# Kernel tuning notes

Measured on AMD Instinct MI355X. Metric: run time of the kernel, lower is better.

The kernel has to match this reference:

```python
import jax, jax.numpy as jnp
from jax import lax

D_MODEL = 1024
BATCH = 8
SEQ = 2048
DEPTH = 2
DEC_BATCH = 128
DEC_SEQ = 1
PAST_LEN = 16384

D_POOL = D_MODEL // 2
POOL_WINDOWS = (2, 4, 8, 16)
POOL_GROUPS = len(POOL_WINDOWS)
POOL_GW = D_POOL // POOL_GROUPS
POOL_STATE = max(POOL_WINDOWS) - 1
D_RNN = D_MODEL
RNN_HEADS = 8
RNN_HD = D_RNN // RNN_HEADS
CONV_WIDTH = 4
LRU_C = 8.0
D_CHUNK = D_MODEL // 2
CHUNK = 128
CHUNK_GROUPS = 4
CHUNK_GW = D_CHUNK // CHUNK_GROUPS
N_BRANCH = 3
D_FF = 3 * D_MODEL
FFN_CONV = 3
EPS = 1e-6
IN_COLS = D_POOL + 2 * D_RNN + 2 * D_CHUNK + N_BRANCH * D_MODEL
IN_SPLITS = (D_POOL, D_POOL + D_RNN, D_POOL + 2 * D_RNN, D_POOL + 2 * D_RNN + 2 * D_CHUNK)


def rmsnorm(x, g):
    xf = x.astype(jnp.float32)
    y = xf * lax.rsqrt(jnp.mean(xf * xf, axis=-1, keepdims=True) + EPS)
    return (y * g.astype(jnp.float32)).astype(x.dtype)


def causal_dwconv(x_ext, w, b):
    c = x_ext.shape[-1]
    y = lax.conv_general_dilated(x_ext, w[:, None, :].astype(x_ext.dtype), window_strides=(1,),
                                 padding='VALID', dimension_numbers=('NWC', 'WIO', 'NWC'),
                                 feature_group_count=c)
    return y + b


def multiscale_pool(a_ext, pos, pool_w, pool_scale):
    bn, length, _ = a_ext.shape
    t = length - POOL_STATE
    af = a_ext.astype(jnp.float32)
    cs = jnp.concatenate([jnp.zeros((bn, 1, D_POOL), jnp.float32), jnp.cumsum(af, axis=1)], axis=1)
    hi = cs[:, POOL_STATE + 1:]
    lo = jnp.concatenate([cs[:, POOL_STATE + 1 - w: POOL_STATE + 1 - w + t, g * POOL_GW:(g + 1) * POOL_GW]
                          for g, w in enumerate(POOL_WINDOWS)], axis=-1)
    win = jnp.repeat(jnp.array(POOL_WINDOWS, jnp.int32), POOL_GW)
    cnt = jnp.minimum(pos[:, None] + 1, win[None, :]).astype(jnp.float32)
    d = (hi - lo) / cnt - af[:, POOL_STATE:]
    d = d.reshape(bn, t, POOL_GROUPS, POOL_GW)
    y = jnp.einsum('btgi,gij->btgj', d, pool_w.astype(jnp.float32)).reshape(bn, t, D_POOL)
    return (y * pool_scale.astype(jnp.float32)).astype(a_ext.dtype)


def block_diag(x, w, b):
    xh = x.reshape(*x.shape[:-1], RNN_HEADS, RNN_HD)
    return jnp.einsum('bthi,hij->bthj', xh, w).reshape(x.shape) + b


def _lin_combine(left, right):
    a_l, b_l = left
    a_r, b_r = right
    return a_l * a_r, a_r * b_l + b_r


def rg_lru(xc, h0, wa, ba, wx, bx, lam):
    r = jax.nn.sigmoid(block_diag(xc, wa, ba).astype(jnp.float32))
    i = jax.nn.sigmoid(block_diag(xc, wx, bx).astype(jnp.float32))
    log_a = -LRU_C * r * jax.nn.softplus(-lam.astype(jnp.float32))
    a = jnp.exp(log_a)
    b = jnp.sqrt(-jnp.expm1(2.0 * log_a)) * (i * xc.astype(jnp.float32))
    b = b.at[:, 0].add(a[:, 0] * h0.astype(jnp.float32))
    _, h = lax.associative_scan(_lin_combine, (a, b), axis=1)
    return h.astype(xc.dtype), h[:, -1].astype(xc.dtype)


def chunk_mlp(uv, vnorm_g, ws, bs):
    u, v = jnp.split(uv, 2, axis=-1)
    v = rmsnorm(v, vnorm_g)
    bn, t, _ = v.shape
    n_chunks = -(-t // CHUNK)
    tp = n_chunks * CHUNK
    vp = jnp.pad(v, ((0, 0), (0, tp - t), (0, 0))).reshape(bn, n_chunks, CHUNK, CHUNK_GROUPS, CHUNK_GW)
    mask = jnp.tril(jnp.ones((CHUNK, CHUNK), dtype=bool))
    ws_c = jnp.where(mask[None], ws, 0)
    mix = jnp.einsum('gij,bcjgd->bcigd', ws_c, vp) + jnp.swapaxes(bs, 0, 1)[:, :, None]
    mix = mix.reshape(bn, tp, D_CHUNK)[:, :t]
    return u * mix, v


def conv_ffn(xn, prefix, wg, wu, cw, cb, wd):
    g_pre = xn @ wg
    ext = jnp.concatenate([prefix.astype(g_pre.dtype), g_pre], axis=1)
    h = jax.nn.gelu(causal_dwconv(ext, cw, cb)) * (xn @ wu)
    return h @ wd, ext[:, -(FFN_CONV - 1):]


def decoder_layer(x, pos, pool_prefix, rconv_prefix, h0, ffn_prefix, lp):
    xn = rmsnorm(x, lp['norm1_g'])
    z = xn @ lp['w_in']
    a_in, b_x, b_gate, c_uv, gates = jnp.split(z, IN_SPLITS, axis=-1)
    a_ext = jnp.concatenate([pool_prefix.astype(a_in.dtype), a_in], axis=1)
    ya = multiscale_pool(a_ext, pos, lp['pool_w'], lp['pool_scale'])
    b_ext = jnp.concatenate([rconv_prefix.astype(b_x.dtype), b_x], axis=1)
    bc = causal_dwconv(b_ext, lp['rnn_conv_w'], lp['rnn_conv_b'])
    h, h_last = rg_lru(bc, h0, lp['lru_wa'], lp['lru_ba'], lp['lru_wx'], lp['lru_bx'], lp['lru_lambda'])
    yb = jax.nn.gelu(b_gate) * h
    yc, v_rows = chunk_mlp(jax.nn.gelu(c_uv), lp['chunk_vnorm_g'], lp['chunk_ws'], lp['chunk_bs'])
    ga, gb, gc = jnp.split(jax.nn.sigmoid(gates), N_BRANCH, axis=-1)
    merged = ga * (ya @ lp['w_pa']) + gb * (yb @ lp['w_pb']) + gc * (yc @ lp['w_pc'])
    x = x + merged @ lp['w_o']
    f, ffn_state = conv_ffn(rmsnorm(x, lp['norm2_g']), ffn_prefix, lp['ffn_wg'], lp['ffn_wu'],
                            lp['ffn_conv_w'], lp['ffn_conv_b'], lp['ffn_wd'])
    x = x + f
    return x, a_ext[:, -POOL_STATE:], b_ext[:, -(CONV_WIDTH - 1):], h_last, ffn_state, v_rows


def setup_inputs(seed: int = 0) -> dict:
    key = jax.random.key(seed)
    ks = jax.random.split(key, 40)
    f32 = jnp.float32

    def nrm(k, shape, scale):
        return jax.random.normal(k, shape, f32) * scale

    u = jax.random.uniform(ks[16], (DEPTH, D_RNN), f32, minval=0.9, maxval=0.999)
    s = u ** (1.0 / LRU_C)
    lam = jnp.log(s) - jnp.log1p(-s)
    return {
        'x_prompt': nrm(ks[0], (BATCH, SEQ, D_MODEL), 1.0),
        'x_sample': nrm(ks[1], (DEC_BATCH, DEC_SEQ, D_MODEL), 1.0),
        'state_pool': nrm(ks[2], (DEPTH, DEC_BATCH, POOL_STATE, D_POOL), 1.0),
        'state_rnn_conv': nrm(ks[3], (DEPTH, DEC_BATCH, CONV_WIDTH - 1, D_RNN), 1.0),
        'state_rnn_h': nrm(ks[4], (DEPTH, DEC_BATCH, D_RNN), 0.5),
        'state_ffn_conv': nrm(ks[5], (DEPTH, DEC_BATCH, FFN_CONV - 1, D_FF), 1.0),
        'norm1_g': 1.0 + nrm(ks[6], (DEPTH, D_MODEL), 0.05),
        'w_in': nrm(ks[7], (DEPTH, D_MODEL, IN_COLS), D_MODEL ** -0.5),
        'pool_w': nrm(ks[8], (DEPTH, POOL_GROUPS, POOL_GW, POOL_GW), POOL_GW ** -0.5),
        'pool_scale': 1.0 + nrm(ks[9], (DEPTH, D_POOL), 0.05),
        'rnn_conv_w': nrm(ks[10], (DEPTH, CONV_WIDTH, D_RNN), CONV_WIDTH ** -0.5),
        'rnn_conv_b': nrm(ks[11], (DEPTH, D_RNN), 0.01),
        'lru_wa': nrm(ks[12], (DEPTH, RNN_HEADS, RNN_HD, RNN_HD), RNN_HD ** -0.5),
        'lru_ba': nrm(ks[13], (DEPTH, D_RNN), 0.01),
        'lru_wx': nrm(ks[14], (DEPTH, RNN_HEADS, RNN_HD, RNN_HD), RNN_HD ** -0.5),
        'lru_bx': nrm(ks[15], (DEPTH, D_RNN), 0.01),
        'lru_lambda': lam,
        'chunk_vnorm_g': 1.0 + nrm(ks[17], (DEPTH, D_CHUNK), 0.05),
        'chunk_ws': nrm(ks[18], (DEPTH, CHUNK_GROUPS, CHUNK, CHUNK), CHUNK ** -0.5),
        'chunk_bs': 1.0 + nrm(ks[19], (DEPTH, CHUNK_GROUPS, CHUNK), 0.01),
        'w_pa': nrm(ks[20], (DEPTH, D_POOL, D_MODEL), D_POOL ** -0.5),
        'w_pb': nrm(ks[21], (DEPTH, D_RNN, D_MODEL), D_RNN ** -0.5),
        'w_pc': nrm(ks[22], (DEPTH, D_CHUNK, D_MODEL), D_CHUNK ** -0.5),
        'w_o': nrm(ks[23], (DEPTH, D_MODEL, D_MODEL), D_MODEL ** -0.5),
        'norm2_g': 1.0 + nrm(ks[24], (DEPTH, D_MODEL), 0.05),
        'ffn_wg': nrm(ks[25], (DEPTH, D_MODEL, D_FF), D_MODEL ** -0.5),
        'ffn_wu': nrm(ks[26], (DEPTH, D_MODEL, D_FF), D_MODEL ** -0.5),
        'ffn_conv_w': nrm(ks[27], (DEPTH, FFN_CONV, D_FF), FFN_CONV ** -0.5),
        'ffn_conv_b': nrm(ks[28], (DEPTH, D_FF), 0.01),
        'ffn_wd': nrm(ks[29], (DEPTH, D_FF, D_MODEL), D_FF ** -0.5),
        'final_norm_g': 1.0 + nrm(ks[30], (D_MODEL,), 0.05),
    }


def reference(x_prompt, x_sample, state_pool, state_rnn_conv, state_rnn_h, state_ffn_conv,
              norm1_g, w_in, pool_w, pool_scale, rnn_conv_w, rnn_conv_b, lru_wa, lru_ba, lru_wx, lru_bx,
              lru_lambda, chunk_vnorm_g, chunk_ws, chunk_bs, w_pa, w_pb, w_pc, w_o, norm2_g,
              ffn_wg, ffn_wu, ffn_conv_w, ffn_conv_b, ffn_wd, final_norm_g):
    bp, tp = x_prompt.shape[0], x_prompt.shape[1]
    ts = x_sample.shape[1]
    pos_p = jnp.arange(tp, dtype=jnp.int32)
    pos_s = PAST_LEN + jnp.arange(ts, dtype=jnp.int32)
    dt = x_prompt.dtype
    xp, xs = x_prompt, x_sample
    pool_p, pool_s, rc_p, rc_s, h_p, h_s, ff_p, ff_s, cv_s = [], [], [], [], [], [], [], [], []
    for l in range(DEPTH):
        lp = {'norm1_g': norm1_g[l], 'w_in': w_in[l], 'pool_w': pool_w[l], 'pool_scale': pool_scale[l],
              'rnn_conv_w': rnn_conv_w[l], 'rnn_conv_b': rnn_conv_b[l], 'lru_wa': lru_wa[l],
              'lru_ba': lru_ba[l], 'lru_wx': lru_wx[l], 'lru_bx': lru_bx[l], 'lru_lambda': lru_lambda[l],
              'chunk_vnorm_g': chunk_vnorm_g[l], 'chunk_ws': chunk_ws[l], 'chunk_bs': chunk_bs[l],
              'w_pa': w_pa[l], 'w_pb': w_pb[l], 'w_pc': w_pc[l], 'w_o': w_o[l], 'norm2_g': norm2_g[l],
              'ffn_wg': ffn_wg[l], 'ffn_wu': ffn_wu[l], 'ffn_conv_w': ffn_conv_w[l],
              'ffn_conv_b': ffn_conv_b[l], 'ffn_wd': ffn_wd[l]}
        xp, a1, b1, c1, d1, _ = decoder_layer(
            xp, pos_p, jnp.zeros((bp, POOL_STATE, D_POOL), dt), jnp.zeros((bp, CONV_WIDTH - 1, D_RNN), dt),
            jnp.zeros((bp, D_RNN), dt), jnp.zeros((bp, FFN_CONV - 1, D_FF), dt), lp)
        xs, a2, b2, c2, d2, v2 = decoder_layer(
            xs, pos_s, state_pool[l], state_rnn_conv[l], state_rnn_h[l], state_ffn_conv[l], lp)
        pool_p.append(a1); pool_s.append(a2)
        rc_p.append(b1); rc_s.append(b2)
        h_p.append(c1); h_s.append(c2)
        ff_p.append(d1); ff_s.append(d2)
        cv_s.append(v2)
    y_prompt = rmsnorm(xp, final_norm_g)
    y_sample = rmsnorm(xs, final_norm_g)
    return (y_prompt, y_sample,
            jnp.stack(pool_p), jnp.stack(pool_s),
            jnp.stack(rc_p), jnp.stack(rc_s),
            jnp.stack(h_p), jnp.stack(h_s),
            jnp.stack(ff_p), jnp.stack(ff_s),
            jnp.stack(cv_s))
```

## Files before the change

kernel.hip:

```cpp
#include <hip/hip_runtime.h>
#include <hip/hip_cooperative_groups.h>
#include <cstdio>
#include <cstdint>
namespace cg = cooperative_groups;

#define LAS __attribute__((address_space(3)))
typedef unsigned short bf16_t;
typedef short bf16x8 __attribute__((ext_vector_type(8)));
typedef float f32x4 __attribute__((ext_vector_type(4)));
typedef float f32x2 __attribute__((ext_vector_type(2)));
typedef unsigned u32x4 __attribute__((ext_vector_type(4)));
typedef unsigned u32x2 __attribute__((ext_vector_type(2)));

constexpr int DM = 1024, NB = 8, SEQ = 2048, MPR = NB * SEQ, NS = 128, MROWS = MPR + NS, MPAD = 16640, NTM = MPAD / 256;
constexpr int DPOOL = 512, DRNN = 1024, DCH = 512, DFF = 3072, INCOLS = 6656, ZC = 3584;
constexpr int NLAYER = 2, PH_PER_LAYER = 13, NPH = NLAYER * PH_PER_LAYER + 1;
constexpr size_t O_Y = 0;
constexpr size_t O_POOL_P = (size_t)MROWS * DM;
constexpr size_t O_POOL_S = O_POOL_P + (size_t)2 * NB * 15 * DPOOL;
constexpr size_t O_RC_P = O_POOL_S + (size_t)2 * NS * 15 * DPOOL;
constexpr size_t O_RC_S = O_RC_P + (size_t)2 * NB * 3 * DRNN;
constexpr size_t O_H_P = O_RC_S + (size_t)2 * NS * 3 * DRNN;
constexpr size_t O_H_S = O_H_P + (size_t)2 * NB * DRNN;
constexpr size_t O_FF_P = O_H_S + (size_t)2 * NS * DRNN;
// ... 192 lines not shown
                        if (row < MPR) { const int t = row & 2047, b = row >> 11;
                            if (pn < 2) { if (t >= 2033) o = out + O_POOL_P + ((size_t)(l * NB + b) * 15 + (t - 2033)) * DPOOL + c; }
                            else { if (t >= 2045) o = out + O_RC_P + ((size_t)(l * NB + b) * 3 + (t - 2045)) * DRNN + c; } }
                        else if (row < MROWS) { const int s = row - MPR;
                            if (pn < 2) o = out + O_POOL_S + ((size_t)(l * NS + s) * 15 + 14) * DPOOL + c;
                            else o = out + O_RC_S + ((size_t)(l * NS + s) * 3 + 2) * DRNN + c; }
                        if (o) { *(f32x4*)o = v0; *(f32x4*)(o + 4) = v1; }
                    }
                    if (act) { v0 = gelu4(v0); v1 = gelu4(v1); }
                    *(u32x4*)(base + (size_t)row * ld + c) = pack8(v0, v1);
                    asm volatile("" ::: "memory");
                }
            }
    }
    __device__ __forceinline__ void sample(int row, int col, f32x4 v) const {
        const int s = row - MPR; bf16_t* dst;
        if (col < 512) { dst = Z + (size_t)row * 512 + col; *(f32x4*)(out + O_POOL_S + ((size_t)(l * NS + s) * 15 + 14) * DPOOL + col) = v; }
        else if (col < 1536) { dst = Z + UE + (size_t)row * 1024 + (col - 512); *(f32x4*)(out + O_RC_S + ((size_t)(l * NS + s) * 3 + 2) * DRNN + (col - 512)) = v; }
        else if (col < 2560) { dst = Z + 3 * UE + (size_t)row * 1024 + (col - 1536); v = gelu4(v); }
        else if (col < 3072) { dst = Z + 5 * UE + (size_t)row * 512 + (col - 2560); v = gelu4(v); }
        else { dst = Z + 6 * UE + (size_t)row * 512 + (col - 3072); v = gelu4(v); }
        u32x2 w; w.x = pk2(v[0], v[1]); w.y = pk2(v[2], v[3]); *(u32x2*)dst = w;
    }
};
struct EpiRI {
    static constexpr bool PERM = true;
    const bf16_t* BC; bf16_t* LA; bf16_t* BV; const float* ba; const float* bx; const float* sp;
    __device__ __forceinline__ void operator()(EPI_ARGS) const {
        const int ch = u.pn * 128 + wc * 32 + 8 * fq;
#pragma unroll
        for (int n = 0; n < 2; ++n) {
            const f32x4 ba0 = *(const f32x4*)(ba + ch + 4 * n), bx0 = *(const f32x4*)(bx + ch + 4 * n), sp0 = *(const f32x4*)(sp + ch + 4 * n);
#pragma unroll
            for (int ai = 0; ai < 2; ++ai)
#pragma unroll
                for (int m = 0; m < 4; ++m) {
                    const int row = u.pm * 256 + ai * 128 + wr * 64 + m * 16 + fr;
                    const u32x2 xw = *(const u32x2*)(BC + (size_t)row * DRNN + ch + 4 * n);
                    const f32x4 xc = (f32x4){bf_lo(xw.x), bf_hi(xw.x), bf_lo(xw.y), bf_hi(xw.y)};
                    const f32x4 r0 = sigm4(acc[ai][0][m][n] + ba0), i0 = sigm4(acc[ai][1][m][n] + bx0);
                    const f32x4 la0 = r0 * sp0; f32x4 b0;
#pragma unroll
                    for (int j = 0; j < 4; ++j) { const float x = -2.f * la0[j];
                        const float em = x < 0.03f ? x * (1.f - x * (0.5f - x * (0.16666667f - x * 0.041666668f))) : 1.f - __expf(-x);
                        b0[j] = __builtin_sqrtf(em) * i0[j] * xc[j]; }
                    u32x2 wl, wb; wl.x = pk2(la0[0], la0[1]); wl.y = pk2(la0[2], la0[3]); wb.x = pk2(b0[0], b0[1]); wb.y = pk2(b0[2], b0[3]);
                    *(u32x2*)(LA + (size_t)row * DRNN + ch + 4 * n) = wl;
                    *(u32x2*)(BV + (size_t)row * DRNN + ch + 4 * n) = wb;
                    asm volatile("" ::: "memory");
                }
        }
    }
    __device__ __forceinline__ void sample2(int row, int ch, f32x4 vr, f32x4 vi) const {
        const f32x4 ba0 = *(const f32x4*)(ba + ch), bx0 = *(const f32x4*)(bx + ch), sp0 = *(const f32x4*)(sp + ch);
        const u32x2 xw = *(const u32x2*)(BC + (size_t)row * DRNN + ch);
        const f32x4 xc = (f32x4){bf_lo(xw.x), bf_hi(xw.x), bf_lo(xw.y), bf_hi(xw.y)};
        const f32x4 r0 = sigm4(vr + ba0), i0 = sigm4(vi + bx0), la0 = r0 * sp0; f32x4 b0;
#pragma unroll
        for (int j = 0; j < 4; ++j) { const float x = -2.f * la0[j];
            const float em = x < 0.03f ? x * (1.f - x * (0.5f - x * (0.16666667f - x * 0.041666668f))) : 1.f - __expf(-x);
            b0[j] = __builtin_sqrtf(em) * i0[j] * xc[j]; }
        u32x2 wl, wb; wl.x = pk2(la0[0], la0[1]); wl.y = pk2(la0[2], la0[3]); wb.x = pk2(b0[0], b0[1]); wb.y = pk2(b0[2], b0[3]);
        *(u32x2*)(LA + (size_t)row * DRNN + ch) = wl; *(u32x2*)(BV + (size_t)row * DRNN + ch) = wb;
    }
};
struct EpiG {
    static constexpr bool PERM = true;
    bf16_t* G;
    __device__ __forceinline__ void operator()(EPI_ARGS) const {
#pragma unroll
        for (int ai = 0; ai < 2; ++ai)
#pragma unroll
            for (int m = 0; m < 4; ++m) {
                const int row = u.pm * 256 + ai * 128 + wr * 64 + m * 16 + fr;
#pragma unroll
                for (int bj = 0; bj < 2; ++bj) {
                    const int c = u.pn * 256 + bj * 128 + wc * 32 + 8 * fq;
                    *(u32x4*)(G + (size_t)row * 3072 + c) = pack8(sigm4(acc[ai][bj][m][0]), sigm4(acc[ai][bj][m][1]));
                    asm volatile("" ::: "memory");
                }
            }
    }
    __device__ __forceinline__ void sample(int row, int col, f32x4 v) const {
        v = sigm4(v); u32x2 w; w.x = pk2(v[0], v[1]); w.y = pk2(v[2], v[3]); *(u32x2*)(G + (size_t)row * 3072 + col) = w;
    }
};
struct EpiP {
    static constexpr bool PERM = true;
    bf16_t* G; int goff;
    __device__ __forceinline__ void operator()(EPI_ARGS) const {
#pragma unroll
        for (int ai = 0; ai < 2; ++ai)
#pragma unroll
            for (int m = 0; m < 4; ++m) {
                const int row = u.pm * 256 + ai * 128 + wr * 64 + m * 16 + fr;
#pragma unroll
                for (int bj = 0; bj < 2; ++bj) {
                    const int c = goff + u.pn * 256 + bj * 128 + wc * 32 + 8 * fq;
                    u32x4* p = (u32x4*)(G + (size_t)row * 3072 + c);
                    const F8 gt = unpack8(*p);
                    *p = pack8(gt.a * acc[ai][bj][m][0], gt.b * acc[ai][bj][m][1]);
                    asm volatile("" ::: "memory");
                }
            }
    }
    __device__ __forceinline__ void sample(int row, int col, f32x4 v) const {
        u32x2* p = (u32x2*)(G + (size_t)row * 3072 + goff + col); const u32x2 g = *p;
        u32x2 w; w.x = pk2(bf_lo(g.x) * v[0], bf_hi(g.x) * v[1]); w.y = pk2(bf_lo(g.y) * v[2], bf_hi(g.y) * v[3]); *p = w;
    }
};
struct EpiX {
    static constexpr bool PERM = false;
    const float* xin_p; const float* xin_s; float* xout;
    __device__ __forceinline__ void operator()(EPI_ARGS) const {
#pragma unroll
        for (int ai = 0; ai < 2; ++ai)
#pragma unroll
            for (int m = 0; m < 4; ++m) {
                const int row = u.pm * 256 + ai * 128 + wr * 64 + m * 16 + fr;
                if (row < MROWS) {
                    const float* src = row < MPR ? xin_p + (size_t)row * DM : xin_s + (size_t)(row - MPR) * DM;
                    float* dst = xout + (size_t)row * DM;
#pragma unroll
                    for (int bj = 0; bj < 2; ++bj)
#pragma unroll
                        for (int n = 0; n < 2; ++n) {
                            const int c = u.pn * 256 + bj * 128 + wc * 32 + 16 * n + 4 * fq;
                            *(f32x4*)(dst + c) = *(const f32x4*)(src + c) + acc[ai][bj][m][n];
                        }
                    asm volatile("" ::: "memory");
                }
            }
    }
    __device__ __forceinline__ void sample(int row, int col, f32x4 v) const {
        *(f32x4*)(xout + (size_t)row * DM + col) = *(const f32x4*)(xin_s + (size_t)(row - MPR) * DM + col) + v;
    }
};
struct EpiGpre {
    static constexpr bool PERM = true;
    bf16_t* GP; float* out; int l;
    __device__ __forceinline__ void operator()(EPI_ARGS) const {
        const bool st = ((u.pm & 7) == 7) || u.pm == 64;
#pragma unroll
        for (int ai = 0; ai < 2; ++ai)
#pragma unroll
            for (int m = 0; m < 4; ++m) {
                const int row = u.pm * 256 + ai * 128 + wr * 64 + m * 16 + fr;
#pragma unroll
                for (int bj = 0; bj < 2; ++bj) {
                    const f32x4 v0 = acc[ai][bj][m][0], v1 = acc[ai][bj][m][1];
                    const int c = u.pn * 256 + bj * 128 + wc * 32 + 8 * fq;
                    if (st) {
                        float* o = nullptr;
                        if (row < MPR) { const int t = row & 2047, b = row >> 11; if (t >= 2046) o = out + O_FF_P + ((size_t)(l * NB + b) * 2 + (t - 2046)) * DFF + c; }
                        else if (row < MROWS) { const int s = row - MPR; o = out + O_FF_S + ((size_t)(l * NS + s) * 2 + 1) * DFF + c; }
                        if (o) { *(f32x4*)o = v0; *(f32x4*)(o + 4) = v1; }
                    }
                    *(u32x4*)(GP + (size_t)row * 3072 + c) = pack8(v0, v1);
                    asm volatile("" ::: "memory");
                }
            }
    }
    __device__ __forceinline__ void sample(int row, int col, f32x4 v) const {
        *(f32x4*)(out + O_FF_S + ((size_t)(l * NS + (row - MPR)) * 2 + 1) * DFF + col) = v;
        u32x2 w; w.x = pk2(v[0], v[1]); w.y = pk2(v[2], v[3]); *(u32x2*)(GP + (size_t)row * 3072 + col) = w;
    }
};
struct EpiH {
    static constexpr bool PERM = true;
    const bf16_t* GP; bf16_t* H; const float* cw; const float* cb; const float* st;
    __device__ __forceinline__ void operator()(EPI_ARGS) const {
#pragma unroll
        for (int bj = 0; bj < 2; ++bj) {
            const int c = u.pn * 256 + bj * 128 + wc * 32 + 8 * fq;
            const f32x4 w00 = *(const f32x4*)(cw + c), w01 = *(const f32x4*)(cw + c + 4);
            const f32x4 w10 = *(const f32x4*)(cw + DFF + c), w11 = *(const f32x4*)(cw + DFF + c + 4);
            const f32x4 w20 = *(const f32x4*)(cw + 2 * DFF + c), w21 = *(const f32x4*)(cw + 2 * DFF + c + 4);
            const f32x4 cb0 = *(const f32x4*)(cb + c), cb1 = *(const f32x4*)(cb + c + 4);
#pragma unroll
            for (int ai = 0; ai < 2; ++ai)
#pragma unroll
                for (int m = 0; m < 4; ++m) {
                    const int row = u.pm * 256 + ai * 128 + wr * 64 + m * 16 + fr;
                    const F8 g0 = unpack8(*(const u32x4*)(GP + (size_t)row * 3072 + c));
                    f32x4 s0 = cb0 + w20 * g0.a, s1 = cb1 + w21 * g0.b;
                    if (row < MPR) { const int t = row & 2047;
                        if (t >= 1) { const F8 g1 = unpack8(*(const u32x4*)(GP + (size_t)(row - 1) * 3072 + c)); s0 += w10 * g1.a; s1 += w11 * g1.b; }
                        if (t >= 2) { const F8 g2 = unpack8(*(const u32x4*)(GP + (size_t)(row - 2) * 3072 + c)); s0 += w00 * g2.a; s1 += w01 * g2.b; } }
                    else if (row < MROWS) { const float* sp = st + (size_t)(row - MPR) * 2 * DFF + c;
                        s0 += w00 * *(const f32x4*)sp + w10 * *(const f32x4*)(sp + DFF); s1 += w01 * *(const f32x4*)(sp + 4) + w11 * *(const f32x4*)(sp + DFF + 4); }
                    *(u32x4*)(H + (size_t)row * 3072 + c) = pack8(gelu4(s0) * acc[ai][bj][m][0], gelu4(s1) * acc[ai][bj][m][1]);
                    asm volatile("" ::: "memory");
                }
        }
    }
    __device__ __forceinline__ void sample(int row, int col, f32x4 v) const {
        const u32x2 gw = *(const u32x2*)(GP + (size_t)row * 3072 + col); const f32x4 g0 = (f32x4){bf_lo(gw.x), bf_hi(gw.x), bf_lo(gw.y), bf_hi(gw.y)};
        const float* sp = st + (size_t)(row - MPR) * 2 * DFF + col;
        const f32x4 s0 = *(const f32x4*)(cb + col) + *(const f32x4*)(cw + 2 * DFF + col) * g0 + *(const f32x4*)(cw + col) * *(const f32x4*)sp + *(const f32x4*)(cw + DFF + col) * *(const f32x4*)(sp + DFF);
        const f32x4 h = gelu4(s0) * v; u32x2 w; w.x = pk2(h[0], h[1]); w.y = pk2(h[2], h[3]); *(u32x2*)(H + (size_t)row * 3072 + col) = w;
    }
};

template <bool DUAL, class Epi>
__device__ __forceinline__ void sample_gemm(LAS unsigned char* lds, const bf16_t* A, int lda, const bf16_t* Bt, int ldb, int K, int nstrips, int bid, int G, const Epi& E) {
    int tid = threadIdx.x; asm volatile("" : "+v"(tid));
    const int kw = __builtin_amdgcn_readfirstlane(tid >> 6), lane = tid & 63, fr = lane & 15, fq = lane >> 4;
    const int kslice = K >> 3, nks = kslice >> 5;
    LAS f32x4* part = (LAS f32x4*)lds;
    for (int strip = G - 1 - bid; strip < nstrips; strip += G) {
        int n0 = strip * 16, acol = 0, h = 0, cc = 0;
        if (DUAL) { h = strip >> 3; cc = (strip & 7) * 16; n0 = h * 256 + cc; acol = (h & ~1) * 128; }
        f32x4 acc[8], acc2[8];
#pragma unroll
        for (int m = 0; m < 8; ++m) { acc[m] = (f32x4){0.f, 0.f, 0.f, 0.f}; acc2[m] = acc[m]; }
        const bf16_t* bp = Bt + (size_t)(n0 + fr) * ldb + kw * kslice + 8 * fq;
        const bf16_t* ap = A + (size_t)fr * lda + acol + kw * kslice + 8 * fq;
#pragma unroll 2
        for (int ks = 0; ks < nks; ++ks) {
            const bf16x8 b = *(const bf16x8*)(bp + ks * 32);
            bf16x8 b2; if (DUAL) b2 = *(const bf16x8*)(bp + (size_t)128 * ldb + ks * 32);
#pragma unroll
            for (int m = 0; m < 8; ++m) { const bf16x8 a = *(const bf16x8*)(ap + (size_t)(16 * m) * lda + ks * 32);
                acc[m] = __builtin_amdgcn_mfma_f32_16x16x32_bf16(b, a, acc[m], 0, 0, 0);
                if (DUAL) acc2[m] = __builtin_amdgcn_mfma_f32_16x16x32_bf16(b2, a, acc2[m], 0, 0, 0); }
        }
#pragma unroll
        for (int m = 0; m < 8; ++m) part[(kw * 8 + m) * 64 + lane] = acc[m];
        __syncthreads();
        f32x4 v = part[kw * 64 + lane];
#pragma unroll
        for (int k2 = 1; k2 < 8; ++k2) v += part[(k2 * 8 + kw) * 64 + lane];
        const int row = MPR + 16 * kw + fr;
        if constexpr (DUAL) {
            __syncthreads();
#pragma unroll
            for (int m = 0; m < 8; ++m) part[(kw * 8 + m) * 64 + lane] = acc2[m];
            __syncthreads();
            f32x4 v2 = part[kw * 64 + lane];
#pragma unroll
            for (int k2 = 1; k2 < 8; ++k2) v2 += part[(k2 * 8 + kw) * 64 + lane];
            E.sample2(row, h * 128 + cc + 4 * fq, v, v2);
        } else E.sample(row, n0 + 4 * fq, v);
        __syncthreads();
    }
}


__device__ __forceinline__ void transpose_item(const float* W, int K, int N, bf16_t* WT, LAS float* scr, int item, int lane) {
    const int nblk = N / 32, kb = item / nblk, nb = item % nblk, k0 = 64 * kb, n0 = 32 * nb;
#pragma unroll 8
    for (int i = 0; i < 32; ++i) { const int kk = 2 * i + (lane >> 5); scr[kk * 33 + (lane & 31)] = W[(size_t)(k0 + kk) * N + n0 + (lane & 31)]; }
    asm volatile("s_waitcnt lgkmcnt(0)" ::: "memory");
    const int c = lane & 7;
#pragma unroll
    for (int j = 0; j < 4; ++j) { const int n = (lane >> 3) + 8 * j; const LAS float* s = scr + (8 * c) * 33 + n;
        u32x4 o; o.x = pk2(s[0 * 33], s[1 * 33]); o.y = pk2(s[2 * 33], s[3 * 33]); o.z = pk2(s[4 * 33], s[5 * 33]); o.w = pk2(s[6 * 33], s[7 * 33]);
        *(u32x4*)(WT + (size_t)(n0 + n) * K + k0 + 8 * c) = o; }
// ... 18 lines not shown
}

__device__ __forceinline__ void phase_prep(const Params& p, int l, LAS unsigned char* lds, const float* xp, const float* xs, int bid, int G) {
    int tid = threadIdx.x; asm volatile("" : "+v"(tid));
    const int wave = tid >> 6, lane = tid & 63;
    const int gw = bid * 8 + wave, ngw = G * 8;
    bf16_t* W = (bf16_t*)(p.ws + WS_W);
    LAS float* scr = (LAS float*)(lds + wave * 8448);
    const float* w_in = p.in[7] + (size_t)l * DM * INCOLS; const float* w_pb = p.in[21] + (size_t)l * DRNN * DM; const float* w_pc = p.in[22] + (size_t)l * DCH * DM;
    const float* w_o = p.in[23] + (size_t)l * DM * DM; const float* wg = p.in[25] + (size_t)l * DM * DFF; const float* wu = p.in[26] + (size_t)l * DM * DFF; const float* wd = p.in[29] + (size_t)l * DFF * DM;
    constexpr int I_IN = (DM / 64) * (INCOLS / 32), I_PB = (DRNN / 64) * (DM / 32), I_PC = (DCH / 64) * (DM / 32), I_O = (DM / 64) * (DM / 32), I_G = (DM / 64) * (DFF / 32), I_D = (DFF / 64) * (DM / 32);
    constexpr int NITEMS = I_IN + I_PB + I_PC + I_O + 2 * I_G + I_D;
    for (int it = gw; it < NITEMS; it += ngw) {
        int r = it;
        if (r < I_IN) { transpose_item(w_in, DM, INCOLS, W + W_IN, scr, r, lane); continue; } r -= I_IN;
        if (r < I_PB) { transpose_item(w_pb, DRNN, DM, W + W_PB, scr, r, lane); continue; } r -= I_PB;
        if (r < I_PC) { transpose_item(w_pc, DCH, DM, W + W_PC, scr, r, lane); continue; } r -= I_PC;
        if (r < I_O) { transpose_item(w_o, DM, DM, W + W_O, scr, r, lane); continue; } r -= I_O;
        if (r < I_G) { transpose_item(wg, DM, DFF, W + W_G, scr, r, lane); continue; } r -= I_G;
        if (r < I_G) { transpose_item(wu, DM, DFF, W + W_U, scr, r, lane); continue; } r -= I_G;
        transpose_item(wd, DFF, DM, W + W_D, scr, r, lane);
    }
    const int gt = bid * 512 + tid, ngt = G * 512;
    { const float* pw = p.in[8] + (size_t)l * 4 * 128 * 128; const float* ps = p.in[9] + (size_t)l * DPOOL; const float* w_pa = p.in[20] + (size_t)l * DPOOL * DM;
      for (int idx = gt; idx < DPOOL * DM; idx += ngt) { const int n = idx & 1023, kp = idx >> 10, g = kp >> 7;
          const float* pr = pw + (size_t)kp * 128; const float* sr = ps + g * 128; const float* wr_ = w_pa + (size_t)g * 128 * DM + n; float s = 0.f;
#pragma unroll 8
          for (int j = 0; j < 128; ++j) s += pr[j] * sr[j] * wr_[(size_t)j * DM];
          W[W_PA + (size_t)n * DPOOL + kp] = f2bf(s); } }
    { const float* wa = p.in[12] + (size_t)l * 8 * 128 * 128; const float* wx = p.in[14] + (size_t)l * 8 * 128 * 128;
      for (int idx = gt; idx < 8 * 256 * 256; idx += ngt) { const int k = idx & 255, n = (idx >> 8) & 255, h = idx >> 16; float v = 0.f;
          if ((k >> 7) == (h & 1)) v = (n < 128 ? wa : wx)[((size_t)h * 128 + (k & 127)) * 128 + (n & 127)];
          W[W_RI + idx] = f2bf(v); } }
    if (gt < DRNN) ((float*)(p.ws + WS_SP))[gt] = -8.f * log1pf(__expf(-p.in[16][(size_t)l * DRNN + gt]));
    rms_rows(xp, xs, p.in[6] + (size_t)l * DM, (bf16_t*)(p.ws + WS_XN), gw, ngw, lane);
}

__device__ __forceinline__ void phase_mix(const Params& p, int l, LAS unsigned char* lds, int bid, int G) {
    int tid = threadIdx.x; asm volatile("" : "+v"(tid));
    const int wave = tid >> 6, lane = tid & 63;
    const bf16_t* Za = (const bf16_t*)(p.ws + WS_Z); const bf16_t* Zbx = Za + UE; const bf16_t* Zgu = Za + 5 * UE; const bf16_t* Zgv = Za + 6 * UE;
    bf16_t* Y0 = (bf16_t*)(p.ws + WS_Y); bf16_t* Yd = Y0 + 2 * UE; bf16_t* Yc = Y0 + 3 * UE;
    const float* vg = p.in[17] + (size_t)l * DCH; const float* cws = p.in[18] + (size_t)l * 4 * 128 * 128; const float* cbs = p.in[19] + (size_t)l * 4 * 128;
    if (bid < 128) {
        const int r0 = bid * 128;
        LAS float* rstd = (LAS float*)lds; LAS bf16_t* VT = (LAS bf16_t*)(lds + 1024);
        { const int j = tid >> 2, q = tid & 3; const u32x4* src = (const u32x4*)(Zgv + (size_t)(r0 + j) * DCH + q * 128); float s = 0.f;
#pragma unroll
          for (int i = 0; i < 16; ++i) { const F8 v = unpack8(src[i]); s += (v.a[0] * v.a[0] + v.a[1] * v.a[1]) + (v.a[2] * v.a[2] + v.a[3] * v.a[3]) + (v.b[0] * v.b[0] + v.b[1] * v.b[1]) + (v.b[2] * v.b[2] + v.b[3] * v.b[3]); }
          s += __shfl_xor(s, 1); s += __shfl_xor(s, 2);
          if (q == 0) rstd[j] = rsqrtf(s * (1.f / DCH) + 1e-6f); }
        __syncthreads();
        const int fr = lane & 15, fq = lane >> 4;
        for (int g = 0; g < 4; ++g) {
            { const int j = tid >> 2, q = tid & 3; const float rs = rstd[j];
              const u32x4* src = (const u32x4*)(Zgv + (size_t)(r0 + j) * DCH + g * 128 + q * 32); const float* gg = vg + g * 128 + q * 32;
#pragma unroll
              for (int i = 0; i < 4; ++i) { const F8 v = unpack8(src[i]); const f32x4 g0 = *(const f32x4*)(gg + 8 * i), g1 = *(const f32x4*)(gg + 8 * i + 4);
                  const int d = q * 32 + 8 * i;
#pragma unroll
                  for (int e = 0; e < 4; ++e) { VT[(d + e) * 136 + j] = f2bf(v.a[e] * rs * g0[e]); VT[(d + 4 + e) * 136 + j] = f2bf(v.b[e] * rs * g1[e]); } } }
            __syncthreads();
            const int i = 16 * wave + fr; bf16x8 af[4];
#pragma unroll
            for (int ks = 0; ks < 4; ++ks) { const int k0 = 32 * ks + 8 * fq; const float* wrow = cws + ((size_t)g * 128 + i) * 128 + k0;
                const f32x4 a0 = *(const f32x4*)wrow, a1 = *(const f32x4*)(wrow + 4); u32x4 w;
                w.x = pk2(k0 + 0 <= i ? a0[0] : 0.f, k0 + 1 <= i ? a0[1] : 0.f); w.y = pk2(k0 + 2 <= i ? a0[2] : 0.f, k0 + 3 <= i ? a0[3] : 0.f);
// ... 193 lines not shown
    __syncthreads();
}

__global__ void __launch_bounds__(512, 2) mega(Params pk) {
    extern __shared__ __attribute__((aligned(16))) unsigned char shm[];
    LAS unsigned char* lds = (LAS unsigned char*)shm;
    cg::grid_group grid = cg::this_grid();
    volatile LAS unsigned* bst = (volatile LAS unsigned*)(lds + 131072 + 1024);
    if (threadIdx.x < 2) bst[threadIdx.x] = 0u;
    if (blockIdx.x == 0) for (int i = threadIdx.x; i < XCD_BAR_WORDS; i += 512) ((unsigned*)(pk.ws + WS_BAR))[i] = 0u;
    __syncthreads();
    bool posted = false;
    for (int ph = pk.ph_lo; ph < pk.ph_hi; ++ph) {
        Params p = pk; int G = gridDim.x, bid = blockIdx.x;
        asm volatile("" : "+s"(p.ws), "+s"(p.out), "+s"(G), "+s"(bid));
        bf16_t* XN = (bf16_t*)(p.ws + WS_XN); bf16_t* Z = (bf16_t*)(p.ws + WS_Z); bf16_t* Y0 = (bf16_t*)(p.ws + WS_Y); bf16_t* W = (bf16_t*)(p.ws + WS_W); bf16_t* H = (bf16_t*)(p.ws + WS_H);
        if (ph == NPH - 1) { phase_final(p, bid, G); }
        else {
            const int l = ph / PH_PER_LAYER, k = ph % PH_PER_LAYER;
            const float* xp = l == 0 ? p.in[0] : p.out; const float* xs = l == 0 ? p.in[1] : p.out + (size_t)MPR * DM;
            pg8::Order S; pg8::Gemm g;
            for (int rep = ((REPMASK >> k) & 1u) ? 2 : 1; rep > 0; --rep)
            switch (k) {
            case 0: phase_prep(p, l, lds, xp, xs, bid, G); break;
            case 1: { S.init(64, ZC / 256, G, bid, 0); g = {XN, W + W_IN, DM, DM, DM}; EpiZ E{Z, p.out, l}; pg8::gemm_phase(lds, g, S, E);
                      sample_gemm<false>(lds, XN + (size_t)MPR * DM, DM, W + W_IN, DM, DM, ZC / 16, bid, G, E); } break;
            case 2: phase_mix(p, l, lds, bid, G); break;
            case 3: { S.init(64, 8, G, bid, 1); g = {Y0, W + W_RI, DRNN, 256, 256};
                      EpiRI E{Y0, Z + UE, Z + 5 * UE, p.in[13] + (size_t)l * DRNN, p.in[15] + (size_t)l * DRNN, (const float*)(p.ws + WS_SP)}; pg8::gemm_phase(lds, g, S, E);
                      sample_gemm<true>(lds, Y0 + (size_t)MPR * DRNN, DRNN, W + W_RI, 256, 256, 64, bid, G, E); } break;
            case 4: phase_scan(p, l, lds, bid, G); break;
            case 5: { S.init(64, 12, G, bid, 0); g = {XN, W + W_IN + (size_t)ZC * DM, DM, DM, DM}; EpiG E{Z}; pg8::gemm_phase(lds, g, S, E);
                      sample_gemm<false>(lds, XN + (size_t)MPR * DM, DM, W + W_IN + (size_t)ZC * DM, DM, DM, 3072 / 16, bid, G, E); } break;
            case 6: { { S.init(64, 4, G, bid, 0); g = {Y0 + 2 * UE, W + W_PA, DPOOL, DPOOL, DPOOL}; EpiP E{Z, 0}; pg8::gemm_phase(lds, g, S, E);
                        sample_gemm<false>(lds, Y0 + 2 * UE + (size_t)MPR * DPOOL, DPOOL, W + W_PA, DPOOL, DPOOL, 64, bid, G, E); }
                      { S.init(64, 4, G, bid, 0); g = {Y0, W + W_PB, DRNN, DRNN, DRNN}; EpiP E{Z, 1024}; pg8::gemm_phase(lds, g, S, E);
                        sample_gemm<false>(lds, Y0 + (size_t)MPR * DRNN, DRNN, W + W_PB, DRNN, DRNN, 64, (bid + 64) % G, G, E); }
                      { S.init(64, 4, G, bid, 0); g = {Y0 + 3 * UE, W + W_PC, DCH, DCH, DCH}; EpiP E{Z, 2048}; pg8::gemm_phase(lds, g, S, E);
                        sample_gemm<false>(lds, Y0 + 3 * UE + (size_t)MPR * DCH, DCH, W + W_PC, DCH, DCH, 64, (bid + 128) % G, G, E); } } break;
            case 7: phase_merge(p, bid, G); break;
            case 8: { S.init(64, 4, G, bid, 0); g = {XN, W + W_O, DM, DM, DM}; EpiX E{xp, xs, p.out}; pg8::gemm_phase(lds, g, S, E);
                      sample_gemm<false>(lds, XN + (size_t)MPR * DM, DM, W + W_O, DM, DM, 64, bid, G, E); } break;
            case 9: { int tid = threadIdx.x; asm volatile("" : "+v"(tid)); const int wave = tid >> 6, lane = tid & 63; rms_rows(p.out, p.out + (size_t)MPR * DM, p.in[24] + (size_t)l * DM, XN, bid * 8 + wave, G * 8, lane); } break;
            case 10: { S.init(64, 12, G, bid, 0); g = {XN, W + W_G, DM, DM, DM}; EpiGpre E{Z, p.out, l}; pg8::gemm_phase(lds, g, S, E);
                       sample_gemm<false>(lds, XN + (size_t)MPR * DM, DM, W + W_G, DM, DM, 192, bid, G, E); } break;
            case 11: { S.init(64, 12, G, bid, 0); g = {XN, W + W_U, DM, DM, DM};
                       EpiH E{Z, H, p.in[27] + (size_t)l * 3 * DFF, p.in[28] + (size_t)l * DFF, p.in[5] + (size_t)l * NS * 2 * DFF}; pg8::gemm_phase(lds, g, S, E);
                       sample_gemm<false>(lds, XN + (size_t)MPR * DM, DM, W + W_U, DM, DM, 192, bid, G, E); } break;
            default: { S.init(64, 4, G, bid, 0); g = {H, W + W_D, DFF, DFF, DFF}; EpiX E{p.out, p.out + (size_t)MPR * DM, p.out}; pg8::gemm_phase(lds, g, S, E);
                       sample_gemm<false>(lds, H + (size_t)MPR * DFF, DFF, W + W_D, DFF, DFF, 64, bid, G, E); } break;
            }
        }
        if (ph + 1 < pk.ph_hi) {
            if (!posted) {
                grid.sync(); posted = true;
                if (threadIdx.x == 0) (void)xb_add(&((unsigned*)(pk.ws + WS_BAR))[XB_XCNT(xb_xcc_id())], 1u);
            } else xcd_barrier((unsigned*)(pk.ws + WS_BAR), bst, (unsigned)gridDim.x);
            for (int e = 0; e < EXTRA_SYNCS; ++e) xcd_barrier((unsigned*)(pk.ws + WS_BAR), bst, (unsigned)gridDim.x);
        }
    }
}

extern "C" void kernel_launch(void* const* d_in, const int* in_sizes, int n_in, void* d_out, int out_size, void* d_ws, size_t ws_size, hipStream_t stream) {
    static int grid = 0;
    if (grid == 0) {
        int dev = 0, cus = 0, per_cu = 0;
        hipGetDevice(&dev);
        hipDeviceGetAttribute(&cus, hipDeviceAttributeMultiprocessorCount, dev);
        if (hipFuncSetAttribute((const void*)mega, hipFuncAttributeMaxDynamicSharedMemorySize, LDS_BYTES) != hipSuccess) fprintf(stderr, "kernel_launch: hipFuncSetAttribute failed\n");
        if (hipOccupancyMaxActiveBlocksPerMultiprocessor(&per_cu, (const void*)mega, 512, LDS_BYTES) != hipSuccess || per_cu < 1) { fprintf(stderr, "kernel_launch: occupancy query says %d blocks per CU\n", per_cu); per_cu = 1; }
        (void)hipGetLastError();
        grid = cus;
        if (n_in != 31 || ws_size < WS_END) fprintf(stderr, "kernel_launch: unexpected n_in %d / ws_size %zu (need %zu)\n", n_in, ws_size, (size_t)WS_END);
    }
    Params p{};
    for (int i = 0; i < 31; ++i) p.in[i] = (const float*)d_in[i];
    p.out = (float*)d_out; p.ws = (unsigned char*)d_ws; p.ph_lo = 0; p.ph_hi = NPH;
    void* args[] = {&p};
    hipError_t e = hipLaunchCooperativeKernel((const void*)mega, dim3(grid), dim3(512), args, LDS_BYTES, stream);
    if (e != hipSuccess) fprintf(stderr, "cooperative launch failed: %s (grid %d)\n", hipGetErrorString(e), grid);
}
```

Baseline: 2.322 ms.

## Fuse branch merge into projection epilogues, batch epilogue loads, restructure sample GEMM

The per-branch projection epilogues now write gated outputs straight into a merged buffer, accumulating into it for the second and third branches. This removes the separate merge phase and its grid barrier. Several epilogues (RG-LRU, residual add, FFN conv gate) are restructured to issue all global loads for a group of rows before computing, which increases memory-level parallelism. The sample GEMM loop now loads two k-steps of fragments ahead of the MFMAs using scheduling barriers, and the softplus uses a series approximation for small arguments. The merge relies on the three branch GEMMs in phase 6 hitting the same output tiles in order within each block, since those tiles are accumulated without a barrier between branches.

```diff
diff --git a/kernel.hip b/kernel.hip
--- a/kernel.hip
+++ b/kernel.hip
@@ -248,12 +248,14 @@
         for (int n = 0; n < 2; ++n) {
             const f32x4 ba0 = *(const f32x4*)(ba + ch + 4 * n), bx0 = *(const f32x4*)(bx + ch + 4 * n), sp0 = *(const f32x4*)(sp + ch + 4 * n);
 #pragma unroll
-            for (int ai = 0; ai < 2; ++ai)
+            for (int ai = 0; ai < 2; ++ai) {
+                u32x2 xw[4];
+#pragma unroll
+                for (int m = 0; m < 4; ++m) xw[m] = *(const u32x2*)(BC + (size_t)(u.pm * 256 + ai * 128 + wr * 64 + m * 16 + fr) * DRNN + ch + 4 * n);
 #pragma unroll
                 for (int m = 0; m < 4; ++m) {
                     const int row = u.pm * 256 + ai * 128 + wr * 64 + m * 16 + fr;
-                    const u32x2 xw = *(const u32x2*)(BC + (size_t)row * DRNN + ch + 4 * n);
-                    const f32x4 xc = (f32x4){bf_lo(xw.x), bf_hi(xw.x), bf_lo(xw.y), bf_hi(xw.y)};
+                    const f32x4 xc = (f32x4){bf_lo(xw[m].x), bf_hi(xw[m].x), bf_lo(xw[m].y), bf_hi(xw[m].y)};
                     const f32x4 r0 = sigm4(acc[ai][0][m][n] + ba0), i0 = sigm4(acc[ai][1][m][n] + bx0);
                     const f32x4 la0 = r0 * sp0; f32x4 b0;
 #pragma unroll
@@ -263,8 +265,9 @@
                     u32x2 wl, wb; wl.x = pk2(la0[0], la0[1]); wl.y = pk2(la0[2], la0[3]); wb.x = pk2(b0[0], b0[1]); wb.y = pk2(b0[2], b0[3]);
                     *(u32x2*)(LA + (size_t)row * DRNN + ch + 4 * n) = wl;
                     *(u32x2*)(BV + (size_t)row * DRNN + ch + 4 * n) = wb;
-                    asm volatile("" ::: "memory");
                 }
+                asm volatile("" ::: "memory");
+            }
         }
     }
     __device__ __forceinline__ void sample2(int row, int ch, f32x4 vr, f32x4 vi) const {
@@ -303,26 +306,32 @@
 };
 struct EpiP {
     static constexpr bool PERM = true;
-    bf16_t* G; int goff;
+    const bf16_t* G; bf16_t* M; int goff; int first;
     __device__ __forceinline__ void operator()(EPI_ARGS) const {
 #pragma unroll
         for (int ai = 0; ai < 2; ++ai)
 #pragma unroll
-            for (int m = 0; m < 4; ++m) {
-                const int row = u.pm * 256 + ai * 128 + wr * 64 + m * 16 + fr;
-#pragma unroll
-                for (int bj = 0; bj < 2; ++bj) {
-                    const int c = goff + u.pn * 256 + bj * 128 + wc * 32 + 8 * fq;
-                    u32x4* p = (u32x4*)(G + (size_t)row * 3072 + c);
-                    const F8 gt = unpack8(*p);
-                    *p = pack8(gt.a * acc[ai][bj][m][0], gt.b * acc[ai][bj][m][1]);
-                    asm volatile("" ::: "memory");
-                }
+            for (int bj = 0; bj < 2; ++bj) {
+                const int c = u.pn * 256 + bj * 128 + wc * 32 + 8 * fq;
+                u32x4 gw[4], ow[4];
+#pragma unroll
+                for (int m = 0; m < 4; ++m) { const int row = u.pm * 256 + ai * 128 + wr * 64 + m * 16 + fr;
+                    gw[m] = *(const u32x4*)(G + (size_t)row * 3072 + goff + c);
+                    if (!first) ow[m] = *(const u32x4*)(M + (size_t)row * DM + c); }
+#pragma unroll
+                for (int m = 0; m < 4; ++m) { const int row = u.pm * 256 + ai * 128 + wr * 64 + m * 16 + fr;
+                    const F8 gt = unpack8(gw[m]);
+                    f32x4 o0 = gt.a * acc[ai][bj][m][0], o1 = gt.b * acc[ai][bj][m][1];
+                    if (!first) { const F8 old = unpack8(ow[m]); o0 += old.a; o1 += old.b; }
+                    *(u32x4*)(M + (size_t)row * DM + c) = pack8(o0, o1); }
+                asm volatile("" ::: "memory");
             }
     }
     __device__ __forceinline__ void sample(int row, int col, f32x4 v) const {
-        u32x2* p = (u32x2*)(G + (size_t)row * 3072 + goff + col); const u32x2 g = *p;
-        u32x2 w; w.x = pk2(bf_lo(g.x) * v[0], bf_hi(g.x) * v[1]); w.y = pk2(bf_lo(g.y) * v[2], bf_hi(g.y) * v[3]); *p = w;
+        const u32x2 g = *(const u32x2*)(G + (size_t)row * 3072 + goff + col); u32x2* mp = (u32x2*)(M + (size_t)row * DM + col);
+        f32x4 o = (f32x4){bf_lo(g.x) * v[0], bf_hi(g.x) * v[1], bf_lo(g.y) * v[2], bf_hi(g.y) * v[3]};
+        if (!first) { const u32x2 old = *mp; o += (f32x4){bf_lo(old.x), bf_hi(old.x), bf_lo(old.y), bf_hi(old.y)}; }
+        u32x2 w; w.x = pk2(o[0], o[1]); w.y = pk2(o[2], o[3]); *mp = w;
     }
 };
 struct EpiX {
@@ -332,20 +341,21 @@
 #pragma unroll
         for (int ai = 0; ai < 2; ++ai)
 #pragma unroll
-            for (int m = 0; m < 4; ++m) {
-                const int row = u.pm * 256 + ai * 128 + wr * 64 + m * 16 + fr;
-                if (row < MROWS) {
-                    const float* src = row < MPR ? xin_p + (size_t)row * DM : xin_s + (size_t)(row - MPR) * DM;
-                    float* dst = xout + (size_t)row * DM;
+            for (int mp = 0; mp < 2; ++mp) {
+                f32x4 xv[2][2][2];
+#pragma unroll
+                for (int mm = 0; mm < 2; ++mm) { const int row = u.pm * 256 + ai * 128 + wr * 64 + (2 * mp + mm) * 16 + fr; const float* src = xin_p + (size_t)row * DM;
 #pragma unroll
                     for (int bj = 0; bj < 2; ++bj)
 #pragma unroll
-                        for (int n = 0; n < 2; ++n) {
-                            const int c = u.pn * 256 + bj * 128 + wc * 32 + 16 * n + 4 * fq;
-                            *(f32x4*)(dst + c) = *(const f32x4*)(src + c) + acc[ai][bj][m][n];
-                        }
-                    asm volatile("" ::: "memory");
-                }
+                        for (int n = 0; n < 2; ++n) xv[mm][bj][n] = *(const f32x4*)(src + u.pn * 256 + bj * 128 + wc * 32 + 16 * n + 4 * fq); }
+#pragma unroll
+                for (int mm = 0; mm < 2; ++mm) { const int row = u.pm * 256 + ai * 128 + wr * 64 + (2 * mp + mm) * 16 + fr; float* dst = xout + (size_t)row * DM;
+#pragma unroll
+                    for (int bj = 0; bj < 2; ++bj)
+#pragma unroll
+                        for (int n = 0; n < 2; ++n) *(f32x4*)(dst + u.pn * 256 + bj * 128 + wc * 32 + 16 * n + 4 * fq) = xv[mm][bj][n] + acc[ai][bj][2 * mp + mm][n]; }
+                asm volatile("" ::: "memory");
             }
     }
     __device__ __forceinline__ void sample(int row, int col, f32x4 v) const {
@@ -394,20 +404,21 @@
             const f32x4 w20 = *(const f32x4*)(cw + 2 * DFF + c), w21 = *(const f32x4*)(cw + 2 * DFF + c + 4);
             const f32x4 cb0 = *(const f32x4*)(cb + c), cb1 = *(const f32x4*)(cb + c + 4);
 #pragma unroll
-            for (int ai = 0; ai < 2; ++ai)
-#pragma unroll
-                for (int m = 0; m < 4; ++m) {
-                    const int row = u.pm * 256 + ai * 128 + wr * 64 + m * 16 + fr;
-                    const F8 g0 = unpack8(*(const u32x4*)(GP + (size_t)row * 3072 + c));
-                    f32x4 s0 = cb0 + w20 * g0.a, s1 = cb1 + w21 * g0.b;
-                    if (row < MPR) { const int t = row & 2047;
-                        if (t >= 1) { const F8 g1 = unpack8(*(const u32x4*)(GP + (size_t)(row - 1) * 3072 + c)); s0 += w10 * g1.a; s1 += w11 * g1.b; }
-                        if (t >= 2) { const F8 g2 = unpack8(*(const u32x4*)(GP + (size_t)(row - 2) * 3072 + c)); s0 += w00 * g2.a; s1 += w01 * g2.b; } }
-                    else if (row < MROWS) { const float* sp = st + (size_t)(row - MPR) * 2 * DFF + c;
-                        s0 += w00 * *(const f32x4*)sp + w10 * *(const f32x4*)(sp + DFF); s1 += w01 * *(const f32x4*)(sp + 4) + w11 * *(const f32x4*)(sp + DFF + 4); }
-                    *(u32x4*)(H + (size_t)row * 3072 + c) = pack8(gelu4(s0) * acc[ai][bj][m][0], gelu4(s1) * acc[ai][bj][m][1]);
-                    asm volatile("" ::: "memory");
-                }
+            for (int am = 0; am < 4; ++am) {
+                u32x4 q0[2], q1[2], q2[2];
+#pragma unroll
+                for (int mm = 0; mm < 2; ++mm) { const int row = u.pm * 256 + (am >> 1) * 128 + wr * 64 + ((am & 1) * 2 + mm) * 16 + fr, t = row & 2047;
+                    q0[mm] = *(const u32x4*)(GP + (size_t)row * 3072 + c);
+                    q1[mm] = *(const u32x4*)(GP + (size_t)(t >= 1 ? row - 1 : row) * 3072 + c);
+                    q2[mm] = *(const u32x4*)(GP + (size_t)(t >= 2 ? row - 2 : row) * 3072 + c); }
+#pragma unroll
+                for (int mm = 0; mm < 2; ++mm) { const int ai = am >> 1, m = (am & 1) * 2 + mm; const int row = u.pm * 256 + ai * 128 + wr * 64 + m * 16 + fr, t = row & 2047;
+                    const F8 g0 = unpack8(q0[mm]), g1 = unpack8(q1[mm]), g2 = unpack8(q2[mm]);
+                    const float k1 = t >= 1 ? 1.f : 0.f, k2 = t >= 2 ? 1.f : 0.f;
+                    const f32x4 s0 = cb0 + w20 * g0.a + (w10 * g1.a) * k1 + (w00 * g2.a) * k2, s1 = cb1 + w21 * g0.b + (w11 * g1.b) * k1 + (w01 * g2.b) * k2;
+                    *(u32x4*)(H + (size_t)row * 3072 + c) = pack8(gelu4(s0) * acc[ai][bj][m][0], gelu4(s1) * acc[ai][bj][m][1]); }
+                asm volatile("" ::: "memory");
+            }
         }
     }
     __device__ __forceinline__ void sample(int row, int col, f32x4 v) const {
@@ -430,16 +441,27 @@
         f32x4 acc[8], acc2[8];
 #pragma unroll
         for (int m = 0; m < 8; ++m) { acc[m] = (f32x4){0.f, 0.f, 0.f, 0.f}; acc2[m] = acc[m]; }
+        typedef const __attribute__((address_space(1))) bf16x8* gfrag;
         const bf16_t* bp = Bt + (size_t)(n0 + fr) * ldb + kw * kslice + 8 * fq;
         const bf16_t* ap = A + (size_t)fr * lda + acol + kw * kslice + 8 * fq;
-#pragma unroll 2
-        for (int ks = 0; ks < nks; ++ks) {
-            const bf16x8 b = *(const bf16x8*)(bp + ks * 32);
-            bf16x8 b2; if (DUAL) b2 = *(const bf16x8*)(bp + (size_t)128 * ldb + ks * 32);
-#pragma unroll
-            for (int m = 0; m < 8; ++m) { const bf16x8 a = *(const bf16x8*)(ap + (size_t)(16 * m) * lda + ks * 32);
-                acc[m] = __builtin_amdgcn_mfma_f32_16x16x32_bf16(b, a, acc[m], 0, 0, 0);
-                if (DUAL) acc2[m] = __builtin_amdgcn_mfma_f32_16x16x32_bf16(b2, a, acc2[m], 0, 0, 0); }
+#pragma unroll 1
+        for (int ks0 = 0; ks0 < nks; ks0 += 2) {
+            bf16x8 bb[2], bb2[2], aa[2][8];
+#pragma unroll
+            for (int u = 0; u < 2; ++u) if (ks0 + u < nks) {
+                bb[u] = *(gfrag)(bp + (ks0 + u) * 32);
+                if (DUAL) bb2[u] = *(gfrag)(bp + (size_t)128 * ldb + (ks0 + u) * 32);
+#pragma unroll
+                for (int m = 0; m < 8; ++m) aa[u][m] = *(gfrag)(ap + (size_t)(16 * m) * lda + (ks0 + u) * 32);
+            }
+            __builtin_amdgcn_sched_barrier(0);
+#pragma unroll
+            for (int u = 0; u < 2; ++u) if (ks0 + u < nks) {
+#pragma unroll
+                for (int m = 0; m < 8; ++m) { acc[m] = __builtin_amdgcn_mfma_f32_16x16x32_bf16(bb[u], aa[u][m], acc[m], 0, 0, 0);
+                    if (DUAL) acc2[m] = __builtin_amdgcn_mfma_f32_16x16x32_bf16(bb2[u], aa[u][m], acc2[m], 0, 0, 0); }
+            }
+            __builtin_amdgcn_sched_barrier(0);
         }
 #pragma unroll
         for (int m = 0; m < 8; ++m) part[(kw * 8 + m) * 64 + lane] = acc[m];
@@ -524,7 +546,9 @@
       for (int idx = gt; idx < 8 * 256 * 256; idx += ngt) { const int k = idx & 255, n = (idx >> 8) & 255, h = idx >> 16; float v = 0.f;
           if ((k >> 7) == (h & 1)) v = (n < 128 ? wa : wx)[((size_t)h * 128 + (k & 127)) * 128 + (n & 127)];
           W[W_RI + idx] = f2bf(v); } }
-    if (gt < DRNN) ((float*)(p.ws + WS_SP))[gt] = -8.f * log1pf(__expf(-p.in[16][(size_t)l * DRNN + gt]));
+    if (gt < DRNN) { const float y = __expf(-p.in[16][(size_t)l * DRNN + gt]);
+        const float lp = y < 0.05f ? y * (1.f - y * (0.5f - y * (0.33333334f - y * (0.25f - y * 0.2f)))) : __logf(1.f + y);
+        ((float*)(p.ws + WS_SP))[gt] = -8.f * lp; }
     rms_rows(xp, xs, p.in[6] + (size_t)l * DM, (bf16_t*)(p.ws + WS_XN), gw, ngw, lane);
 }
 
@@ -784,13 +808,13 @@
             case 4: phase_scan(p, l, lds, bid, G); break;
             case 5: { S.init(64, 12, G, bid, 0); g = {XN, W + W_IN + (size_t)ZC * DM, DM, DM, DM}; EpiG E{Z}; pg8::gemm_phase(lds, g, S, E);
                       sample_gemm<false>(lds, XN + (size_t)MPR * DM, DM, W + W_IN + (size_t)ZC * DM, DM, DM, 3072 / 16, bid, G, E); } break;
-            case 6: { { S.init(64, 4, G, bid, 0); g = {Y0 + 2 * UE, W + W_PA, DPOOL, DPOOL, DPOOL}; EpiP E{Z, 0}; pg8::gemm_phase(lds, g, S, E);
+            case 6: { { S.init(64, 4, G, bid, 0); g = {Y0 + 2 * UE, W + W_PA, DPOOL, DPOOL, DPOOL}; EpiP E{Z, XN, 0, 1}; pg8::gemm_phase(lds, g, S, E);
                         sample_gemm<false>(lds, Y0 + 2 * UE + (size_t)MPR * DPOOL, DPOOL, W + W_PA, DPOOL, DPOOL, 64, bid, G, E); }
-                      { S.init(64, 4, G, bid, 0); g = {Y0, W + W_PB, DRNN, DRNN, DRNN}; EpiP E{Z, 1024}; pg8::gemm_phase(lds, g, S, E);
-                        sample_gemm<false>(lds, Y0 + (size_t)MPR * DRNN, DRNN, W + W_PB, DRNN, DRNN, 64, (bid + 64) % G, G, E); }
-                      { S.init(64, 4, G, bid, 0); g = {Y0 + 3 * UE, W + W_PC, DCH, DCH, DCH}; EpiP E{Z, 2048}; pg8::gemm_phase(lds, g, S, E);
-                        sample_gemm<false>(lds, Y0 + 3 * UE + (size_t)MPR * DCH, DCH, W + W_PC, DCH, DCH, 64, (bid + 128) % G, G, E); } } break;
-            case 7: phase_merge(p, bid, G); break;
+                      { S.init(64, 4, G, bid, 0); g = {Y0, W + W_PB, DRNN, DRNN, DRNN}; EpiP E{Z, XN, 1024, 0}; pg8::gemm_phase(lds, g, S, E);
+                        sample_gemm<false>(lds, Y0 + (size_t)MPR * DRNN, DRNN, W + W_PB, DRNN, DRNN, 64, bid, G, E); }
+                      { S.init(64, 4, G, bid, 0); g = {Y0 + 3 * UE, W + W_PC, DCH, DCH, DCH}; EpiP E{Z, XN, 2048, 0}; pg8::gemm_phase(lds, g, S, E);
+                        sample_gemm<false>(lds, Y0 + 3 * UE + (size_t)MPR * DCH, DCH, W + W_PC, DCH, DCH, 64, bid, G, E); } } break;
+            case 7: break;
             case 8: { S.init(64, 4, G, bid, 0); g = {XN, W + W_O, DM, DM, DM}; EpiX E{xp, xs, p.out}; pg8::gemm_phase(lds, g, S, E);
                       sample_gemm<false>(lds, XN + (size_t)MPR * DM, DM, W + W_O, DM, DM, 64, bid, G, E); } break;
             case 9: { int tid = threadIdx.x; asm volatile("" : "+v"(tid)); const int wave = tid >> 6, lane = tid & 63; rms_rows(p.out, p.out + (size_t)MPR * DM, p.in[24] + (size_t)l * DM, XN, bid * 8 + wave, G * 8, lane); } break;
@@ -803,7 +827,7 @@
                        sample_gemm<false>(lds, H + (size_t)MPR * DFF, DFF, W + W_D, DFF, DFF, 64, bid, G, E); } break;
             }
         }
-        if (ph + 1 < pk.ph_hi) {
+        if (ph + 1 < pk.ph_hi && (ph % PH_PER_LAYER) != 7) {
             if (!posted) {
                 grid.sync(); posted = true;
                 if (threadIdx.x == 0) (void)xb_add(&((unsigned*)(pk.ws + WS_BAR))[XB_XCNT(xb_xcc_id())], 1u);
```

New measurement: 2.268 ms. 2.3% less time.
